# Kernel optimization log

Measured on AMD Instinct MI355X. Metric: run time of the kernel, lower is better.

The kernel has to match this reference:

```python
import math
import jax
import jax.numpy as jnp
from jax import lax

D_MODEL = 2048
BATCH = 4
SEQ = 2048
DEPTH = 1
DEC_BATCH = 128
DEC_SEQ = 1
PAST_LEN = 16384

POOL_WIDTH = D_MODEL // 2
POOL_WINDOWS = (2, 4, 8, 16)
POOL_GROUPS = len(POOL_WINDOWS)
POOL_GROUP_DIM = POOL_WIDTH // POOL_GROUPS
POOL_BUF = max(POOL_WINDOWS) - 1

SSM_WIDTH = D_MODEL // 2
SSM_GROUP_CH = 16
SSM_GROUPS = SSM_WIDTH // SSM_GROUP_CH
SSM_STATE = 64
SSM_DT_MIN = 0.001
SSM_DT_MAX = 0.1

XA_HEADS = 4
XA_HEAD_DIM = D_MODEL // 8
XA_WIDTH = XA_HEADS * XA_HEAD_DIM
XA_SCALE = XA_HEAD_DIM ** -0.5
N_MEM = 256

N_BRANCH = 3
OFF_SSM = POOL_WIDTH
OFF_XA = POOL_WIDTH + SSM_WIDTH
OFF_GATE = POOL_WIDTH + SSM_WIDTH + XA_WIDTH
IN_WIDTH = OFF_GATE + N_BRANCH * D_MODEL

D_FF = 256 * ((8 * D_MODEL // 3 + 255) // 256)
RMS_EPS = 1e-6


def rmsnorm(x, g):
    xf = x.astype(jnp.float32)
    y = xf * lax.rsqrt(jnp.mean(xf * xf, axis=-1, keepdims=True) + RMS_EPS)
    return (y * g.astype(jnp.float32)).astype(x.dtype)


def swiglu(x, w_gate, w_up, w_down):
    return (jax.nn.silu(x @ w_gate) * (x @ w_up)) @ w_down


def multiscale_pool(u, buf, pos, w_grp, scale, w_proj):
    b, l, _ = u.shape
    ext = jnp.concatenate([buf.astype(jnp.float32), u.astype(jnp.float32)], axis=1)
    cs = jnp.concatenate([jnp.zeros_like(ext[:, :1]), jnp.cumsum(ext, axis=1)], axis=1)
    end = cs[:, POOL_BUF + 1:]
    means = []
    for k, w in enumerate(POOL_WINDOWS):
        ch = slice(k * POOL_GROUP_DIM, (k + 1) * POOL_GROUP_DIM)
        start = POOL_BUF + 1 - w
        win_sum = end[..., ch] - cs[:, start:start + l, ch]
        count = jnp.minimum(pos + 1, w).astype(jnp.float32)[None, :, None]
        means.append(win_sum / count)
    diff = jnp.concatenate(means, axis=-1) - ext[:, POOL_BUF:]
    diff = diff.astype(u.dtype).reshape(b, l, POOL_GROUPS, POOL_GROUP_DIM)
    z = jnp.einsum('blgc,gcd->blgd', diff, w_grp).reshape(b, l, POOL_WIDTH) * scale
    return z @ w_proj, ext[:, -POOL_BUF:].astype(buf.dtype)


def _cplx_affine_combine(e1, e2):
    a1r, a1i, b1r, b1i = e1
    a2r, a2i, b2r, b2i = e2
    return (a1r * a2r - a1i * a2i,
            a1r * a2i + a1i * a2r,
            a2r * b1r - a2i * b1i + b2r,
            a2r * b1i + a2i * b1r + b2i)


def s5_ssm(u, h_re, h_im, a_re, a_im, log_step, b_re, b_im, c_re, c_im, d_skip):
    bt, l, _ = u.shape
    f32 = jnp.float32
    uf = u.astype(f32).reshape(bt, l, SSM_GROUPS, SSM_GROUP_CH)
    a_re = a_re.astype(f32)
    a_im = a_im.astype(f32)
    dt = jnp.exp(log_step.astype(f32))[:, None]
    mag = jnp.exp(a_re * dt)
    ang = a_im * dt
    lb_re = mag * jnp.cos(ang)
    lb_im = mag * jnp.sin(ang)
    den = a_re * a_re + a_im * a_im
    n_re = lb_re - 1.0
    f_re = (n_re * a_re + lb_im * a_im) / den
    f_im = (lb_im * a_re - n_re * a_im) / den
    b_re = b_re.astype(f32)
    b_im = b_im.astype(f32)
    bb_re = f_re[..., None] * b_re - f_im[..., None] * b_im
    bb_im = f_re[..., None] * b_im + f_im[..., None] * b_re
    bu_re = jnp.einsum('blgh,gnh->blgn', uf, bb_re)
    bu_im = jnp.einsum('blgh,gnh->blgn', uf, bb_im)
    h_re = h_re.astype(f32)
    h_im = h_im.astype(f32)
    bu_re = bu_re.at[:, 0].add(lb_re * h_re - lb_im * h_im)
    bu_im = bu_im.at[:, 0].add(lb_re * h_im + lb_im * h_re)
    a_seq_re = jnp.broadcast_to(lb_re, (1, l) + lb_re.shape)
    a_seq_im = jnp.broadcast_to(lb_im, (1, l) + lb_im.shape)
    _, _, x_re, x_im = lax.associative_scan(
        _cplx_affine_combine, (a_seq_re, a_seq_im, bu_re, bu_im), axis=1)
    y = (jnp.einsum('blgn,ghn->blgh', x_re, c_re.astype(f32))
         - jnp.einsum('blgn,ghn->blgh', x_im, c_im.astype(f32)))
    y = y.reshape(bt, l, SSM_WIDTH) + d_skip.astype(f32) * uf.reshape(bt, l, SSM_WIDTH)
    return y.astype(u.dtype), x_re[:, -1], x_im[:, -1]


def memory_kv(mem, g_mem, w_mem_k, w_mem_v):
    b, m, _ = mem.shape
    mn = rmsnorm(mem, g_mem)
    k = (mn @ w_mem_k).reshape(b, m, XA_HEADS, XA_HEAD_DIM)
    v = (mn @ w_mem_v).reshape(b, m, XA_HEADS, XA_HEAD_DIM)
    return k, v


def cross_attend(q, mem_k, mem_v, w_o):
    b, l, _ = q.shape
    qh = q.reshape(b, l, XA_HEADS, XA_HEAD_DIM).astype(jnp.float32)
    s = jnp.einsum('blhd,bmhd->bhlm', qh, mem_k.astype(jnp.float32)) * XA_SCALE
    p = jax.nn.softmax(s, axis=-1)
    o = jnp.einsum('bhlm,bmhd->blhd', p, mem_v.astype(jnp.float32)).astype(q.dtype)
    return o.reshape(b, l, XA_WIDTH) @ w_o


def decoder_layer(x, pos, mem_k, mem_v, pool_buf, h_re, h_im, p):
    b, l, _ = x.shape
    h = x + 0.5 * rmsnorm(swiglu(rmsnorm(x, p['g_ff1_pre']), p['w_ff1_gate'], p['w_ff1_up'],
                                  p['w_ff1_down']), p['g_ff1_post'])
    xn = rmsnorm(h, p['g_mix_pre'])
    proj = xn @ p['w_in']
    u_pool, u_ssm, q, gate_logits = jnp.split(proj, [OFF_SSM, OFF_XA, OFF_GATE], axis=-1)
    o_pool, new_buf = multiscale_pool(u_pool, pool_buf, pos, p['w_pool_grp'], p['pool_scale'],
                                      p['w_pool_out'])
    y_ssm, new_re, new_im = s5_ssm(u_ssm, h_re, h_im, p['ssm_a_re'], p['ssm_a_im'], p['ssm_log_step'],
                                   p['ssm_b_re'], p['ssm_b_im'], p['ssm_c_re'], p['ssm_c_im'],
                                   p['ssm_d'])
    g = jax.nn.gelu(y_ssm)
    o_ssm = (g @ p['w_glu_val']) * jax.nn.sigmoid(g @ p['w_glu_gate'])
    o_xa = cross_attend(q, mem_k, mem_v, p['w_xa_out'])
    gates = jax.nn.sigmoid(gate_logits.reshape(b, l, N_BRANCH, D_MODEL))
    merged = gates[:, :, 0] * o_pool + gates[:, :, 1] * o_ssm + gates[:, :, 2] * o_xa
    h = h + rmsnorm(merged @ p['w_out'], p['g_mix_post'])
    h = h + 0.5 * rmsnorm(swiglu(rmsnorm(h, p['g_ff2_pre']), p['w_ff2_gate'], p['w_ff2_up'],
                                  p['w_ff2_down']), p['g_ff2_post'])
    return h, new_buf, new_re, new_im


def setup_inputs(seed: int = 0) -> dict:
    key = jax.random.key(seed)
    keys = jax.random.split(key, 48)
    counter = [0]
    f32 = jnp.float32

    def nk():
        k = keys[counter[0]]
        counter[0] += 1
        return k

    def dense(shape, fan_in):
        return jax.random.normal(nk(), shape, f32) * fan_in ** -0.5

    def gain():
        return 1.0 + 0.02 * jax.random.normal(nk(), (DEPTH, D_MODEL), f32)

    L = DEPTH
    inp = {}
    inp['x_prompt'] = jax.random.normal(nk(), (BATCH, SEQ, D_MODEL), f32)
    inp['x_sample'] = jax.random.normal(nk(), (DEC_BATCH, DEC_SEQ, D_MODEL), f32)
    inp['mem_prompt'] = jax.random.normal(nk(), (BATCH, N_MEM, D_MODEL), f32)
    inp['cache_mem_k'] = jax.random.normal(nk(), (L, DEC_BATCH, N_MEM, XA_HEADS, XA_HEAD_DIM), f32)
    inp['cache_mem_v'] = jax.random.normal(nk(), (L, DEC_BATCH, N_MEM, XA_HEADS, XA_HEAD_DIM), f32)
    inp['state_pool'] = jax.random.normal(nk(), (L, DEC_BATCH, POOL_BUF, POOL_WIDTH), f32)
    inp['state_ssm_re'] = 0.1 * jax.random.normal(nk(), (L, DEC_BATCH, SSM_GROUPS, SSM_STATE), f32)
    inp['state_ssm_im'] = 0.1 * jax.random.normal(nk(), (L, DEC_BATCH, SSM_GROUPS, SSM_STATE), f32)
    inp['g_ff1_pre'] = gain()
    inp['w_ff1_gate'] = dense((L, D_MODEL, D_FF), D_MODEL)
    inp['w_ff1_up'] = dense((L, D_MODEL, D_FF), D_MODEL)
    inp['w_ff1_down'] = dense((L, D_FF, D_MODEL), D_FF)
    inp['g_ff1_post'] = gain()
    inp['g_mix_pre'] = gain()
    inp['w_in'] = dense((L, D_MODEL, IN_WIDTH), D_MODEL)
    inp['w_pool_grp'] = dense((L, POOL_GROUPS, POOL_GROUP_DIM, POOL_GROUP_DIM), POOL_GROUP_DIM)
    inp['pool_scale'] = 1.0 + 0.1 * jax.random.normal(nk(), (L, POOL_WIDTH), f32)
    inp['w_pool_out'] = dense((L, POOL_WIDTH, D_MODEL), POOL_WIDTH)
    inp['ssm_a_re'] = -0.5 * jnp.exp(0.05 * jax.random.normal(nk(), (L, SSM_GROUPS, SSM_STATE), f32))
    n_idx = jnp.arange(SSM_STATE, dtype=f32)[None, None, :]
    inp['ssm_a_im'] = math.pi * n_idx + 0.01 * jax.random.normal(nk(), (L, SSM_GROUPS, SSM_STATE), f32)
    inp['ssm_log_step'] = jax.random.uniform(nk(), (L, SSM_GROUPS), f32,
                                             minval=math.log(SSM_DT_MIN), maxval=math.log(SSM_DT_MAX))
    inp['ssm_b_re'] = dense((L, SSM_GROUPS, SSM_STATE, SSM_GROUP_CH), 2 * SSM_GROUP_CH)
    inp['ssm_b_im'] = dense((L, SSM_GROUPS, SSM_STATE, SSM_GROUP_CH), 2 * SSM_GROUP_CH)
    inp['ssm_c_re'] = dense((L, SSM_GROUPS, SSM_GROUP_CH, SSM_STATE), 2 * SSM_STATE)
    inp['ssm_c_im'] = dense((L, SSM_GROUPS, SSM_GROUP_CH, SSM_STATE), 2 * SSM_STATE)
    inp['ssm_d'] = jax.random.normal(nk(), (L, SSM_WIDTH), f32)
    inp['w_glu_val'] = dense((L, SSM_WIDTH, D_MODEL), SSM_WIDTH)
    inp['w_glu_gate'] = dense((L, SSM_WIDTH, D_MODEL), SSM_WIDTH)
    inp['g_mem'] = gain()
    inp['w_mem_k'] = dense((L, D_MODEL, XA_WIDTH), D_MODEL)
    inp['w_mem_v'] = dense((L, D_MODEL, XA_WIDTH), D_MODEL)
    inp['w_xa_out'] = dense((L, XA_WIDTH, D_MODEL), XA_WIDTH)
    inp['w_out'] = dense((L, D_MODEL, D_MODEL), D_MODEL)
    inp['g_mix_post'] = gain()
    inp['g_ff2_pre'] = gain()
    inp['w_ff2_gate'] = dense((L, D_MODEL, D_FF), D_MODEL)
    inp['w_ff2_up'] = dense((L, D_MODEL, D_FF), D_MODEL)
    inp['w_ff2_down'] = dense((L, D_FF, D_MODEL), D_FF)
    inp['g_ff2_post'] = gain()
    return inp


def reference(x_prompt, x_sample, mem_prompt, cache_mem_k, cache_mem_v, state_pool, state_ssm_re,
              state_ssm_im, g_ff1_pre, w_ff1_gate, w_ff1_up, w_ff1_down, g_ff1_post, g_mix_pre, w_in,
              w_pool_grp, pool_scale, w_pool_out, ssm_a_re, ssm_a_im, ssm_log_step, ssm_b_re, ssm_b_im,
              ssm_c_re, ssm_c_im, ssm_d, w_glu_val, w_glu_gate, g_mem, w_mem_k, w_mem_v, w_xa_out,
              w_out, g_mix_post, g_ff2_pre, w_ff2_gate, w_ff2_up, w_ff2_down, g_ff2_post):
    weights = dict(g_ff1_pre=g_ff1_pre, w_ff1_gate=w_ff1_gate, w_ff1_up=w_ff1_up, w_ff1_down=w_ff1_down,
                   g_ff1_post=g_ff1_post, g_mix_pre=g_mix_pre, w_in=w_in, w_pool_grp=w_pool_grp,
                   pool_scale=pool_scale, w_pool_out=w_pool_out, ssm_a_re=ssm_a_re, ssm_a_im=ssm_a_im,
                   ssm_log_step=ssm_log_step, ssm_b_re=ssm_b_re, ssm_b_im=ssm_b_im, ssm_c_re=ssm_c_re,
                   ssm_c_im=ssm_c_im, ssm_d=ssm_d, w_glu_val=w_glu_val, w_glu_gate=w_glu_gate,
# ... rest of the reference not shown
```

## Files before the change

### kernel.hip

```cpp
#include <hip/hip_runtime.h>
#include <cstdio>
#include <cstdint>

#ifndef MK_SINGLE
#define MK_SINGLE 1
#endif

#define LAS __attribute__((address_space(3)))
typedef unsigned short bf16_t;
typedef short bf16x8 __attribute__((ext_vector_type(8)));
typedef short s16x4 __attribute__((ext_vector_type(4)));
typedef float f32x4 __attribute__((ext_vector_type(4)));
typedef unsigned u32x4 __attribute__((ext_vector_type(4)));
typedef unsigned u32x2 __attribute__((ext_vector_type(2)));

constexpr int DM = 2048, SEQ = 2048, NBAT = 4, MP = NBAT * SEQ, MS = 128, MT = MP + MS, MPAD = 8448, NMT = MPAD / 256;
constexpr int DFF = 5632, NMEM = 256, MEMR = NBAT * NMEM;
constexpr int PW = 1024, GW = 6144;
constexpr float RMS_EPS = 1e-6f;
constexpr int NPHASE = 14;
constexpr int NTHREADS = 512, NWAVES = 8;
constexpr int LDS_BYTES = 147456;

constexpr size_t MiB = (size_t)1 << 20;
constexpr size_t WS_W1GU = 1 * MiB, WS_W1D = 45 * MiB, WS_WIN = 67 * MiB, WS_WPG = 103 * MiB, WS_WPO = 104 * MiB, WS_WGLU = 108 * MiB, WS_WXO = 116 * MiB,
                 WS_WOUT = 120 * MiB, WS_WMKV = 128 * MiB, WS_W2GU = 136 * MiB, WS_W2D = 180 * MiB;
constexpr size_t WS_XN = 202 * MiB, WS_ACT = 235 * MiB, WS_F = 334 * MiB, WS_H = 400 * MiB, WS_UP = 466 * MiB, WS_US = 499 * MiB, WS_Q = 532 * MiB,
                 WS_DIFF = 549 * MiB, WS_Z = 566 * MiB, WS_GS = 583 * MiB, WS_XO = 600 * MiB, WS_MB = 617 * MiB, WS_MEMN = 650 * MiB, WS_KB = 654 * MiB, WS_VT = 656 * MiB,
                 WS_SLAB = 658 * MiB, WS_SLAB7 = 680 * MiB, WS_END = 696 * MiB;
constexpr size_t O_Y = 0, O_MK = 17039360, O_MV = 18087936, O_PP = 19136512, O_SRP = 19197952, O_SIP = 19214336, O_PS = 19230720, O_SRS = 21196800, O_SIS = 21721088;

enum { I_XP = 0, I_XS, I_MEM, I_CK, I_CV, I_SPOOL, I_SRE, I_SIM, I_G1PRE, I_W1G, I_W1U, I_W1D, I_G1POST, I_GMIXPRE, I_WIN, I_WPG, I_PSCALE, I_WPO,
       I_ARE, I_AIM, I_LOGSTEP, I_BRE, I_BIM, I_CRE, I_CIM, I_SSMD, I_WGV, I_WGG, I_GMEM, I_WMK, I_WMV, I_WXO, I_WOUT, I_GMIXPOST, I_G2PRE, I_W2G, I_W2U, I_W2D, I_G2POST, N_IN };

struct Args { const float* in[N_IN]; float* out; unsigned char* ws; int ph_lo, ph_hi; };

#define LDS_WAIT() asm volatile("s_waitcnt lgkmcnt(0)" ::: "memory")
__device__ __forceinline__ unsigned cvt_pk_bf16(float lo, float hi) { unsigned r; asm volatile("v_cvt_pk_bf16_f32 %0, %1, %2" : "=v"(r) : "v"(lo), "v"(hi)); return r; }
__device__ __forceinline__ float bf2f(unsigned short b) { return __uint_as_float(((unsigned)b) << 16); }
__device__ __forceinline__ float wave_sum(float v) {
#pragma unroll
    for (int o = 1; o < 64; o <<= 1) v += __shfl_xor(v, o);
    return v;
}
__device__ __forceinline__ float wave_max(float v) {
#pragma unroll
    for (int o = 1; o < 64; o <<= 1) v = fmaxf(v, __shfl_xor(v, o));
    return v;
}
__device__ __forceinline__ float sigm(float x) { return __builtin_amdgcn_rcpf(1.0f + __expf(-x)); }
__device__ __forceinline__ float gelu_tanh(float x) {
    const float z = 0.7978845608028654f * (x + 0.044715f * x * x * x);
    const float e = __expf(2.0f * z);
    const float th = 1.0f - 2.0f * __builtin_amdgcn_rcpf(e + 1.0f);
    return 0.5f * x * (1.0f + th);
}

__device__ __forceinline__ size_t us_off(size_t row, int c) {
    const int g = c >> 4, w = c & 15;
    return row < (size_t)MP ? ((((row >> 11) * 64 + g) * 2048 + (row & 2047)) * 16 + w) : ((size_t)NBAT * 64 * 2048 * 16 + ((size_t)g * 256 + (row - MP)) * 16 + w);
}
namespace pg8 {
constexpr int BM = 256, BK = 64, HALF = 128, HTB = HALF * BK * 2, STAGE_BYTES = 8 * HTB;
__device__ __forceinline__ int lds_byte(int r, int c) { const int st = (r >> 4) * 2 + (c >> 5), rr = r & 15, cc = c & 31, ob = rr * 64 + cc * 2; return st * 1024 + (ob ^ (((ob >> 9) & 1) << 5)); }
__device__ __forceinline__ void stage_rc(int b, int& R, int& C) { const int st = b / 1024, sb = b % 1024, swz = sb ^ (((sb >> 9) & 1) << 5); R = (st >> 1) * 16 + swz / 64; C = (st & 1) * 32 + (swz % 64) / 2; }
__device__ __forceinline__ int perm32(int rho) { const int n = rho >> 4, i = rho & 15; return 8 * (i >> 2) + 4 * n + (i & 3); }

struct Unit { const char* A; const char* B; int nt, pm, pn, kind, aux; };

__device__ __forceinline__ void tile_of(int L, int nM, int nN, int& pm, int& pn) {
    const int nwg = nM * nN; int wgid = L;
    { const int q = nwg / 8, r = nwg % 8, xcd = wgid % 8, off = wgid / 8; wgid = (xcd < r ? xcd * (q + 1) : r * (q + 1) + (xcd - r) * q) + off; }
    const int nig = 8 * nN, gid = wgid / nig, fm = gid * 8, gsz = (nM - fm) < 8 ? (nM - fm) : 8;
    pm = fm + ((wgid % nig) % gsz); pn = (wgid % nig) / gsz;
}

template <class Epi, class Sched>
__device__ __forceinline__ void gemm_phase(LAS unsigned char* lds, const int lda, const int ldb, const Sched& S, const Epi& E) {
    const int tid = threadIdx.x, wid = __builtin_amdgcn_readfirstlane(tid >> 6), lane = tid & 63, wr = wid >> 2, wc = wid & 3, fr = lane & 15, fq = lane >> 4;
    unsigned voffA[2], voffB[2];
#pragma unroll
    for (int i = 0; i < 2; ++i) { int R, C; stage_rc(tid * 16 + i * 8192, R, C); const int Rb = (R & ~31) + perm32(R & 31);
        voffA[i] = (unsigned)(R * lda + C) * 2u; voffB[i] = (unsigned)(Rb * ldb + C) * 2u; }
    const size_t kstep = (size_t)(BK * 2);
    const size_t hstepA = (size_t)HALF * lda * 2, hstepB = (size_t)HALF * ldb * 2;
    const unsigned ldsw = (unsigned)wid * 1024u;
    const int aoff = lds_byte(wr * 64 + fr, fq * 8), boff = lds_byte(wc * 32 + fr, fq * 8);
#define PG8_SA(b, h) (((b) * 2 + (h)) * HTB)
#define PG8_SB(b, h) ((4 + (b) * 2 + (h)) * HTB)
#define PG8_STAGE(bufoff, gbase, voff) do { _Pragma("unroll") for (int _i = 0; _i < 2; ++_i) \
        __builtin_amdgcn_global_load_lds((const unsigned*)((const char*)(gbase) + (voff)[_i]), (LAS unsigned*)(lds + (bufoff) + ldsw + _i * 8192), 16, 0, 0); } while (0)
#define PG8_LDA(dst, b, h) do { _Pragma("unroll") for (int m = 0; m < 4; ++m) _Pragma("unroll") for (int k = 0; k < 2; ++k) dst[m][k] = *(const LAS bf16x8*)(lds + PG8_SA(b, h) + aoff + m * 2048 + k * 1024); } while (0)
#define PG8_LDB(dst, b, h) do { _Pragma("unroll") for (int n = 0; n < 2; ++n) _Pragma("unroll") for (int k = 0; k < 2; ++k) dst[n][k] = *(const LAS bf16x8*)(lds + PG8_SB(b, h) + boff + n * 2048 + k * 1024); } while (0)
#define PG8_MMA(ai, bj, At, Bt) do { __builtin_amdgcn_s_setprio(3); _Pragma("unroll") for (int m = 0; m < 4; ++m) _Pragma("unroll") for (int n = 0; n < 2; ++n) _Pragma("unroll") for (int k = 0; k < 2; ++k) \
        acc[ai][bj][m][n] = __builtin_amdgcn_mfma_f32_16x16x32_bf16(Bt[n][k], At[m][k], acc[ai][bj][m][n], 0, 0, 0); __builtin_amdgcn_s_setprio(0); } while (0)
#define PG8_WAIT_V(n) asm volatile("s_waitcnt vmcnt(" #n ")" ::: "memory")
#define PG8_WAIT_L(n) asm volatile("s_waitcnt lgkmcnt(" #n ")" ::: "memory")
#define PG8_BAR __builtin_amdgcn_s_barrier()
#define PG8_SCHED __builtin_amdgcn_sched_barrier(0)
    Unit cur, nxt; int ui = 0;
    if (!S.next(0, cur)) return;
    f32x4 acc[2][2][4][2];
#pragma unroll
    for (int a = 0; a < 2; ++a)
#pragma unroll
        for (int b = 0; b < 2; ++b)
#pragma unroll
            for (int m = 0; m < 4; ++m)
#pragma unroll
                for (int n = 0; n < 2; ++n) acc[a][b][m][n] = (f32x4){0.f, 0.f, 0.f, 0.f};
    bf16x8 At[4][2], B0[2][2], B1[2][2];
    const char* cA = cur.A; const char* cB = cur.B;
    PG8_STAGE(PG8_SB(0, 0), cB, voffB); PG8_STAGE(PG8_SB(0, 1), cB + hstepB, voffB); PG8_STAGE(PG8_SA(0, 0), cA, voffA); PG8_STAGE(PG8_SA(0, 1), cA + hstepA, voffA);
    if (wr == 1) PG8_BAR;
    PG8_WAIT_V(2); PG8_BAR;
    PG8_STAGE(PG8_SB(1, 0), cB + kstep, voffB); PG8_STAGE(PG8_SA(1, 0), cA + kstep, voffA); PG8_STAGE(PG8_SB(1, 1), cB + hstepB + kstep, voffB);
    PG8_WAIT_V(6); PG8_BAR;
    for (;;) {
        const bool has_next = S.next(ui + 1, nxt);
        const char* nA = has_next ? nxt.A : cA; const char* nB = has_next ? nxt.B : cB;
        const int nt = cur.nt;
        for (int t = 0; t < nt; t += 2) {
            const bool last = (t == nt - 2);
            const char* a1 = cA + (size_t)(t + 1) * kstep;
            const char* a2 = last ? nA : cA + (size_t)(t + 2) * kstep; const char* b2 = last ? nB : cB + (size_t)(t + 2) * kstep;
            const char* a3 = a2 + kstep; const char* b3 = b2 + kstep;
            PG8_LDB(B0, 0, 0); PG8_LDB(B1, 0, 1); PG8_SCHED; PG8_LDA(At, 0, 0); PG8_STAGE(PG8_SA(1, 1), a1 + hstepA, voffA);
            PG8_WAIT_V(8); PG8_WAIT_L(0); PG8_BAR; PG8_MMA(0, 0, At, B0); PG8_MMA(0, 1, At, B1); PG8_BAR; PG8_SCHED;
            PG8_LDA(At, 0, 1); PG8_STAGE(PG8_SB(0, 0), b2, voffB); PG8_STAGE(PG8_SB(0, 1), b2 + hstepB, voffB); PG8_STAGE(PG8_SA(0, 0), a2, voffA);
            PG8_WAIT_V(8); PG8_WAIT_L(0); PG8_BAR; PG8_MMA(1, 0, At, B0); PG8_MMA(1, 1, At, B1); PG8_BAR; PG8_SCHED;
            PG8_LDB(B0, 1, 0); PG8_LDB(B1, 1, 1); PG8_SCHED; PG8_LDA(At, 1, 0); PG8_STAGE(PG8_SA(0, 1), a2 + hstepA, voffA);
            PG8_WAIT_V(8); PG8_WAIT_L(0); PG8_BAR; PG8_MMA(0, 0, At, B0); PG8_MMA(0, 1, At, B1); PG8_BAR; PG8_SCHED;
            PG8_LDA(At, 1, 1); PG8_STAGE(PG8_SB(1, 0), b3, voffB); PG8_STAGE(PG8_SB(1, 1), b3 + hstepB, voffB); PG8_STAGE(PG8_SA(1, 0), a3, voffA);
            PG8_WAIT_V(8); PG8_WAIT_L(0); PG8_BAR; PG8_MMA(1, 0, At, B0); PG8_MMA(1, 1, At, B1); PG8_BAR; PG8_SCHED;
        }
        if (wr == 0) PG8_BAR;
        E(acc, cur, wr, wc, fr, fq);
        if (!has_next) break;
#pragma unroll
        for (int a = 0; a < 2; ++a)
#pragma unroll
            for (int b = 0; b < 2; ++b)
#pragma unroll
                for (int m = 0; m < 4; ++m)
#pragma unroll
                    for (int n = 0; n < 2; ++n) acc[a][b][m][n] = (f32x4){0.f, 0.f, 0.f, 0.f};
        cur = nxt; cA = nA; cB = nB; ++ui;
        if (wr == 1) PG8_BAR;
    }
    PG8_WAIT_V(0);
    PG8_BAR;
#undef PG8_SA
#undef PG8_SB
#undef PG8_STAGE
#undef PG8_LDA
#undef PG8_LDB
#undef PG8_MMA
#undef PG8_WAIT_V
#undef PG8_WAIT_L
#undef PG8_BAR
#undef PG8_SCHED
}

struct Sched2 {
    const char *A0, *B0; int nM0, nN0, nt0; size_t ta0, tb0, ca0;
    const char *A1, *B1; int nM1, nN1, nt1; size_t ta1, tb1, ca1;
    int G, c;
    __device__ __forceinline__ bool next(int i, Unit& u) const {
        int L = i * G + c; const int n0 = nM0 * nN0, n1 = nM1 * nN1;
        if (L < n0) { int pm, pn; tile_of(L, nM0, nN0, pm, pn); u.A = A0 + (size_t)pm * ta0 + (size_t)pn * ca0; u.B = B0 + (size_t)pn * tb0; u.nt = nt0; u.pm = pm; u.pn = pn; u.kind = 0; u.aux = 0; return true; }
        L -= n0;
        if (L < n1) { int pm, pn; tile_of(L, nM1, nN1, pm, pn); u.A = A1 + (size_t)pm * ta1 + (size_t)pn * ca1; u.B = B1 + (size_t)pn * tb1; u.nt = nt1; u.pm = pm; u.pn = pn; u.kind = 1; u.aux = 0; return true; }
        return false;
    }
};
struct SchedN2 {
    const char *A, *B; int nt; size_t ta, tb; int G, c;
    __device__ __forceinline__ bool next(int i, Unit& u) const {
        const int np = c < 256 ? (256 - c + G - 1) / G : 0;
        if (i < np) { int pm, pn; tile_of(i * G + c, 32, 8, pm, pn); u.A = A + (size_t)pm * ta; u.B = B + (size_t)pn * tb; u.nt = nt; u.pm = pm; u.pn = pn; u.kind = 0; u.aux = 0; return true; }
        const int j = (i - np) * G + c;
        if (j >= 8 * (nt >> 2)) return false;
        const int pn = j & 7, kc = j >> 3;
        u.A = A + (size_t)32 * ta + (size_t)kc * 512; u.B = B + (size_t)pn * tb + (size_t)kc * 512; u.nt = 4; u.pm = 32; u.pn = pn; u.kind = 1; u.aux = kc; return true;
    }
};
struct SchedBr {
    const char *Z, *XO, *GS, *WPO, *WXO, *WGLU; int G, c;
    __device__ __forceinline__ bool next(int i, Unit& u) const {
        const int ns = c < 256 ? (256 - c + G - 1) / G : 0;
        const size_t brow = (size_t)256 * 1024 * 2;
        const bool mini_first = (G == 256) && (c < 128);
        if (mini_first) { if (i == 0) i = 4 * ns; else if (i > 4 * ns) return false; else i -= 1; }
        if (i < 4 * ns) {
            const int s = i >> 2, sub = i & 3; int pm, pn; tile_of(s * G + c, 32, 8, pm, pn);
            const size_t arow = (size_t)pm * 256 * 1024 * 2;
            if (sub == 0) { u.A = Z + arow; u.B = WPO + (size_t)pn * brow; }
            else if (sub == 1) { u.A = XO + arow; u.B = WXO + (size_t)pn * brow; }
            else { u.A = GS + arow; u.B = WGLU + (size_t)(2 * pn + (sub - 2)) * brow; }
            u.nt = 16; u.pm = pm; u.pn = pn; u.kind = sub; u.aux = 0; return true;
        }
        const int j = (i - 4 * ns) * G + c;
        if (j >= 128) return false;
        const int tt = j & 31, kc = j >> 5; const size_t arow = (size_t)32 * 256 * 1024 * 2 + (size_t)kc * 512;
        if (tt < 8) { u.A = Z + arow; u.B = WPO + (size_t)tt * brow + (size_t)kc * 512; }
        else if (tt < 16) { u.A = XO + arow; u.B = WXO + (size_t)(tt - 8) * brow + (size_t)kc * 512; }
        else { u.A = GS + arow; u.B = WGLU + (size_t)(tt - 16) * brow + (size_t)kc * 512; }
        u.nt = 4; u.pm = 32; u.pn = tt; u.kind = 4; u.aux = kc; return true;
    }
};

#define EPI_ARGS const f32x4 (&acc)[2][2][4][2], const Unit& u, int wr, int wc, int fr, int fq
__device__ __forceinline__ u32x4 pack8(const f32x4& a, const f32x4& b) { u32x4 w; w.x = cvt_pk_bf16(a[0], a[1]); w.y = cvt_pk_bf16(a[2], a[3]); w.z = cvt_pk_bf16(b[0], b[1]); w.w = cvt_pk_bf16(b[2], b[3]); return w; }

__device__ __forceinline__ size_t frag_off(int tile, int ai, int m, int bj, int wr, int wc, int fr, int fq) {
    return ((size_t)tile * 16 + (size_t)((ai * 4 + m) * 2 + bj)) * 4096 + (size_t)(((wr * 4 + wc) * 64 + fq * 16 + fr) * 8);
}
struct EpiUp {
    bf16_t* ACT; float* outK; float* outV; bf16_t* KB; bf16_t* VT;
    __device__ __forceinline__ void operator()(EPI_ARGS) const {
        if (u.kind == 0) {
            const int row0 = u.pm * 256 + wr * 64 + fr, a0 = u.pn * 128 + wc * 32 + 8 * fq;
#pragma unroll
            for (int ai = 0; ai < 2; ++ai)
#pragma unroll
                for (int m = 0; m < 4; ++m) {
                    f32x4 v0, v1;
#pragma unroll
                    for (int j = 0; j < 4; ++j) { const float g0 = acc[ai][0][m][0][j], g1 = acc[ai][0][m][1][j];
                        v0[j] = g0 * sigm(g0) * acc[ai][1][m][0][j]; v1[j] = g1 * sigm(g1) * acc[ai][1][m][1][j]; }
                    *(u32x4*)(ACT + (size_t)(row0 + ai * 128 + m * 16) * DFF + a0) = pack8(v0, v1);
                }
        } else {
            const int row0 = u.pm * 256 + wr * 64 + fr;
#pragma unroll
            for (int ai = 0; ai < 2; ++ai)
#pragma unroll
                for (int m = 0; m < 4; ++m) {
                    const int r = row0 + ai * 128 + m * 16;
#pragma unroll
                    for (int bj = 0; bj < 2; ++bj) {
                        const int c0 = u.pn * 256 + bj * 128 + wc * 32 + 8 * fq;
                        const f32x4 v0 = acc[ai][bj][m][0], v1 = acc[ai][bj][m][1];
                        if (u.pn < 4) {
                            float* o = outK + (size_t)r * 1024 + c0; *(f32x4*)o = v0; *(f32x4*)(o + 4) = v1;
                            *(u32x4*)(KB + (size_t)r * 1024 + c0) = pack8(v0, v1);
                        } else {
                            const int cc = c0 - 1024;
                            float* o = outV + (size_t)r * 1024 + cc; *(f32x4*)o = v0; *(f32x4*)(o + 4) = v1;
                            const u32x4 w = pack8(v0, v1);
                            bf16_t* vt = VT + ((size_t)((r >> 8) * 4 + (cc >> 8)) * 256 + (cc & 255)) * 256 + (r & 255);
                            vt[0 * 256] = (bf16_t)(w.x & 0xffff); vt[1 * 256] = (bf16_t)(w.x >> 16); vt[2 * 256] = (bf16_t)(w.y & 0xffff); vt[3 * 256] = (bf16_t)(w.y >> 16);
                            vt[4 * 256] = (bf16_t)(w.z & 0xffff); vt[5 * 256] = (bf16_t)(w.z >> 16); vt[6 * 256] = (bf16_t)(w.w & 0xffff); vt[7 * 256] = (bf16_t)(w.w >> 16);
                        }
                    }
                }
        }
    }
};
struct EpiF32 {
    float* F; float* SLAB;
    __device__ __forceinline__ void operator()(EPI_ARGS) const {
        if (u.kind == 0) {
            const int row0 = u.pm * 256 + wr * 64 + fr;
#pragma unroll
            for (int ai = 0; ai < 2; ++ai)
// ... 556 lines not shown
        for (int j = 0; j < 16; ++j) { const float pj = __shfl(sc[i], 4 * j); o += vv[j] * pj; }
    }
    if (kh == 1) {
        if (epoch > 1u) while (flag[4] != epoch - 1u) __builtin_amdgcn_s_sleep(1);
        *(LAS f32x4*)(xch + 4 * lane) = o; if (lane == 0) { xch[256] = mx; xch[257] = sum; }
        LDS_WAIT();
        __builtin_amdgcn_fence(__ATOMIC_RELEASE, "workgroup");
        if (lane == 0) *flag = epoch;
    } else {
        while (*flag != epoch) __builtin_amdgcn_s_sleep(1);
        __builtin_amdgcn_fence(__ATOMIC_ACQUIRE, "workgroup");
        const volatile LAS float* xv = xch;
        const float mB = xv[256], lB = xv[257];
        f32x4 oB; oB[0] = xv[4 * lane]; oB[1] = xv[4 * lane + 1]; oB[2] = xv[4 * lane + 2]; oB[3] = xv[4 * lane + 3];
        const float M = fmaxf(mx, mB), fa = __expf(mx - M), fb = __expf(mB - M);
        const float inv = 1.0f / (sum * fa + lB * fb);
        o = (o * fa + oB * fb) * inv;
        u32x2 w; w.x = cvt_pk_bf16(o[0], o[1]); w.y = cvt_pk_bf16(o[2], o[3]);
        *(u32x2*)(XO + (size_t)(MP + b) * 1024 + hd * 256 + 4 * lane) = w;
        if (lane == 0) flag[4] = epoch;
    }
}

#define XB_TMO      128
#define XB_XCNT(j)  (256  + 64 * (j))
#define XB_XSUB(j)  (1280 + 64 * (j))
#define XB_XGEN(j)  (2304 + 64 * (j))
#define XB_TOP      3328
#define XB_TOPGEN   3392
#define XCD_BAR_WORDS 3456
#define XB_SPIN_CAP (1u << 18)
__device__ __forceinline__ unsigned xb_ld(unsigned* p)              { return __hip_atomic_load(p, __ATOMIC_RELAXED, __HIP_MEMORY_SCOPE_AGENT); }
__device__ __forceinline__ unsigned xb_add(unsigned* p, unsigned v) { return __hip_atomic_fetch_add(p, v, __ATOMIC_RELAXED, __HIP_MEMORY_SCOPE_AGENT); }
__device__ __forceinline__ unsigned xb_xcc_id() { return (unsigned)__builtin_amdgcn_s_getreg((3 << 11) | 20) & 0xFu; }
#define XB_SPIN(cond, bar) do { unsigned _sp = 0; while (cond) { __builtin_amdgcn_s_sleep(1); \
    if ((++_sp & 255u) == 0u) { if (xb_ld(&(bar)[XB_TMO])) break; if (_sp > XB_SPIN_CAP) { atomicAdd(&(bar)[XB_TMO], 1u); break; } } } } while (0)
struct XcdBarrier { unsigned* bar; unsigned x; volatile LAS unsigned* st; };
__device__ __forceinline__ XcdBarrier xcd_barrier_post(unsigned* bar, volatile LAS unsigned* st) {
    XcdBarrier b; b.bar = bar; b.x = xb_xcc_id(); b.st = st;
    if (threadIdx.x == 0) (void)xb_add(&bar[XB_XCNT(b.x)], 1u);
    return b;
}
__device__ __forceinline__ void xcd_barrier_complete(unsigned* bar, unsigned x, unsigned& nloc, unsigned& nx) {
    const unsigned G = gridDim.x * gridDim.y * gridDim.z;
    unsigned sum, cnt, mine, sp = 0u;
    for (;;) {
        sum = 0u; cnt = 0u; mine = 0u;
#pragma unroll
        for (unsigned j = 0; j < 16; ++j) { const unsigned c = xb_ld(&bar[XB_XCNT(j)]); sum += c; cnt += (c > 0u) ? 1u : 0u; mine = (j == x) ? c : mine; }
        if (sum == G) break;
        __builtin_amdgcn_s_sleep(1);
        if ((++sp & 255u) == 0u) { if (xb_ld(&bar[XB_TMO])) break; if (sp > XB_SPIN_CAP) { atomicAdd(&bar[XB_TMO], 1u); break; } }
    }
    nloc = mine > 0u ? mine : 1u; nx = cnt > 0u ? cnt : 1u;
}
__device__ __forceinline__ void xcd_barrier(const XcdBarrier& b) {
    asm volatile("s_waitcnt vmcnt(0)" ::: "memory");
    __syncthreads();
    if (threadIdx.x == 0) {
        unsigned* bar = b.bar;
        __builtin_amdgcn_s_waitcnt(0);
        unsigned nloc = b.st[0], nx = b.st[1];
        if (nloc == 0u) { xcd_barrier_complete(bar, b.x, nloc, nx); b.st[0] = nloc; b.st[1] = nx; }
        const unsigned old = xb_add(&bar[XB_XSUB(b.x)], 1u);
        const unsigned gen = old / nloc;
        if (old + 1u == (gen + 1u) * nloc) {
            __builtin_amdgcn_fence(__ATOMIC_RELEASE, "agent");
            asm volatile("s_waitcnt vmcnt(0)" ::: "memory");
            const unsigned og = xb_add(&bar[XB_TOP], 1u);
            const unsigned tg = og / nx;
            if (og + 1u == (tg + 1u) * nx) xb_add(&bar[XB_TOPGEN], 1u);
            else XB_SPIN(xb_ld(&bar[XB_TOPGEN]) == tg, bar);
            xb_add(&bar[XB_XGEN(b.x)], 1u);
            __builtin_amdgcn_fence(__ATOMIC_ACQUIRE, "agent");
            asm volatile("s_waitcnt vmcnt(0)" ::: "memory");
        } else {
            asm volatile("buffer_inv sc1" ::: "memory");
            XB_SPIN(xb_ld(&bar[XB_XGEN(b.x)]) == gen, bar);
            asm volatile("s_waitcnt vmcnt(0)" ::: "memory");
        }
    }
    __syncthreads();
}
constexpr int MISC_OFF = LDS_BYTES - 128;
constexpr size_t CTL_ZERO_BYTES = 65536;
constexpr int CW_BAR = 1024;

__global__ void __launch_bounds__(NTHREADS, 2) mk_fwd(Args args) {
    extern __shared__ __attribute__((aligned(16))) unsigned char lds_raw[];
    LAS unsigned char* lds = (LAS unsigned char*)lds_raw;
    const int tid = threadIdx.x, lane = tid & 63, wave = __builtin_amdgcn_readfirstlane(tid >> 6);
    const int G = gridDim.x, bx = blockIdx.x;
    const int gw = bx * NWAVES + wave, ngw = G * NWAVES;
    const int gtid = bx * NTHREADS + tid, ngt = G * NTHREADS;
    unsigned char* ws = args.ws;
    const float* const* in = args.in;
    float* out = args.out;
    bf16_t* W1GU = (bf16_t*)(ws + WS_W1GU); bf16_t* W1D = (bf16_t*)(ws + WS_W1D); bf16_t* WIN = (bf16_t*)(ws + WS_WIN); bf16_t* WPG = (bf16_t*)(ws + WS_WPG);
    bf16_t* WPO = (bf16_t*)(ws + WS_WPO); bf16_t* WGLU = (bf16_t*)(ws + WS_WGLU); bf16_t* WXO = (bf16_t*)(ws + WS_WXO); bf16_t* WOUT = (bf16_t*)(ws + WS_WOUT);
    bf16_t* WMKV = (bf16_t*)(ws + WS_WMKV); bf16_t* W2GU = (bf16_t*)(ws + WS_W2GU); bf16_t* W2D = (bf16_t*)(ws + WS_W2D);
    bf16_t* XN = (bf16_t*)(ws + WS_XN); bf16_t* ACT = (bf16_t*)(ws + WS_ACT); bf16_t* GT = (bf16_t*)(ws + WS_ACT); float* F = (float*)(ws + WS_F); float* H = (float*)(ws + WS_H);
    float* UP = (float*)(ws + WS_UP); float* US = (float*)(ws + WS_US); bf16_t* Q = (bf16_t*)(ws + WS_Q); bf16_t* DIFF = (bf16_t*)(ws + WS_DIFF); bf16_t* WPO2 = (bf16_t*)(ws + WS_Z); bf16_t* WPGS = (bf16_t*)(ws + WS_Z + 8 * MiB); bf16_t* WPGO = (bf16_t*)(ws + WS_Z + 12 * MiB);
    bf16_t* GS = (bf16_t*)(ws + WS_GS); bf16_t* XO = (bf16_t*)(ws + WS_XO); bf16_t* MB = (bf16_t*)(ws + WS_MB); bf16_t* MEMN = (bf16_t*)(ws + WS_MEMN);
    bf16_t* KB = (bf16_t*)(ws + WS_KB); bf16_t* VT = (bf16_t*)(ws + WS_VT); float* SLAB = (float*)(ws + WS_SLAB); float* SLAB7 = (float*)(ws + WS_SLAB7);
    const int lo = args.ph_lo, hi = args.ph_hi;
    LAS float* scr = (LAS float*)(lds + wave * 16640);
    constexpr int IT_GU = (DM / 64) * (DFF / 64), IT_D = IT_GU, IT_IN = (DM / 64) * (9216 / 64), IT_IN_P0 = 2816, IT_PG = 16, IT_1K2K = (1024 / 64) * (2048 / 64), IT_2K1K = IT_1K2K, IT_OUT = 32 * 32;
#define TAIL_BEGIN(units) { const int busy_ = (units) % G; if (bx >= busy_) { const int tw = (bx - busy_) * NWAVES + wave, ntw = (G - busy_) * NWAVES;
#define TAIL_END } }
#if MK_SINGLE
    for (int i = tid; i < LDS_BYTES / 16; i += NTHREADS) ((LAS u32x4*)lds)[i] = (u32x4){0u, 0u, 0u, 0u};
    __syncthreads();
    const XcdBarrier xbar = xcd_barrier_post((unsigned*)ws + CW_BAR, (volatile LAS unsigned*)(lds + MISC_OFF) + 8);
#define GRID_BAR() xcd_barrier(xbar)
#else
#define GRID_BAR() do { } while (0)
#endif
#define IN(k) (lo <= (k) && (k) < hi)
#define SEAM(k) do { if (IN(k) && IN((k) + 1)) GRID_BAR(); } while (0)

    if (IN(0)) {
        constexpr int NITEMS = 2 * IT_GU + IT_IN_P0 + 2 * IT_2K1K;
        for (int it = gw; it < NITEMS; it += ngw) {
            int r = it;
            if (cvt_mat(r, in[I_W1G], DM, DFF, W1GU, 1, 0, scr, lane)) continue;
            if (cvt_mat(r, in[I_W1U], DM, DFF, W1GU, 1, 128, scr, lane)) continue;
            if (cvt_mat(r, in[I_WMK], DM, 1024, WMKV, 0, 0, scr, lane)) continue;
            if (cvt_mat(r, in[I_WMV], DM, 1024, WMKV, 0, 1024, scr, lane)) continue;
            cvt_mat(r, in[I_WIN], DM, 9216, WIN, 0, 0, scr, lane);
        }
        for (int m = gw; m < MT; m += ngw) rms_row_bf16(xrow_ptr(in[I_XP], in[I_XS], m), in[I_G1PRE], XN + (size_t)m * DM, lane);
        for (int m = gw; m < MEMR; m += ngw) rms_row_bf16(in[I_MEM] + (size_t)m * DM, in[I_GMEM], MEMN + (size_t)m * DM, lane);
    }
    SEAM(0);
    if (IN(1)) {
        pg8::Sched2 S; S.A0 = (const char*)XN; S.B0 = (const char*)W1GU; S.nM0 = NMT; S.nN0 = 2 * DFF / 256; S.nt0 = DM / 64; S.ta0 = (size_t)256 * DM * 2; S.tb0 = (size_t)256 * DM * 2; S.ca0 = 0;
        S.A1 = (const char*)MEMN; S.B1 = (const char*)WMKV; S.nM1 = MEMR / 256; S.nN1 = 8; S.nt1 = DM / 64; S.ta1 = (size_t)256 * DM * 2; S.tb1 = (size_t)256 * DM * 2; S.ca1 = 0; S.G = G; S.c = bx;
        pg8::EpiUp E; E.ACT = ACT; E.outK = out + O_MK; E.outV = out + O_MV; E.KB = KB; E.VT = VT;
        pg8::gemm_phase(lds, DM, DM, S, E);
        TAIL_BEGIN(NMT * (2 * DFF / 256) + (MEMR / 256) * 8)
            for (int it = tw; it < IT_D + (IT_IN - IT_IN_P0); it += ntw) { int r = it;
                if (cvt_mat<64>(r, in[I_W1D], DFF, DM, W1D, 0, 0, scr, lane)) continue;
                r += IT_IN_P0; cvt_mat<64>(r, in[I_WIN], DM, 9216, WIN, 0, 0, scr, lane); }
        TAIL_END
    }
    SEAM(1);
    if (IN(2)) {
        pg8::SchedN2 S; S.A = (const char*)ACT; S.B = (const char*)W1D; S.nt = DFF / 64; S.ta = (size_t)256 * DFF * 2; S.tb = (size_t)256 * DFF * 2; S.G = G; S.c = bx;
        pg8::EpiF32 E; E.F = F; E.SLAB = SLAB;
        pg8::gemm_phase(lds, DFF, DFF, S, E);
        TAIL_BEGIN(256 + 8 * (DFF / 256))
            constexpr int NIT = 2 * IT_1K2K;
            for (int it = tw; it < NIT; it += ntw) {
                int r = it;
                if (cvt_mat<64>(r, in[I_WPO], 1024, DM, WPO2, 0, 0, scr, lane, DM)) continue;
                cvt_mat<64>(r, in[I_WXO], 1024, DM, WXO, 0, 0, scr, lane);
            }
            for (int q = tw * 64 + lane; q < 4 * 256 * 32; q += ntw * 64) {
                const int row = q >> 5, d0 = (q & 31) * 8; const float* wp = in[I_WPG] + (size_t)row * 256 + d0; const float* sp = in[I_PSCALE] + (row >> 8) * 256 + d0;
                *(u32x4*)(WPGS + (size_t)row * DM + d0) = pg8::pack8(*(const f32x4*)wp * *(const f32x4*)sp, *(const f32x4*)(wp + 4) * *(const f32x4*)(sp + 4));
            }
        TAIL_END
    }
    SEAM(2);
    if (IN(3)) { rowop_sample<0>(bx, G, wave, lane, lds, SLAB, DFF / 256, in[I_XS], H, in[I_G1POST], in[I_GMIXPRE], XN, nullptr);
        rowop<0>(gw, ngw, lane, F, SLAB, DFF / 256, in[I_XP], in[I_XS], H, in[I_G1POST], in[I_GMIXPRE], XN, nullptr); }
    SEAM(3);
    if (IN(4)) {
        pg8::Sched2 S; S.A0 = (const char*)XN; S.B0 = (const char*)WIN; S.nM0 = NMT; S.nN0 = 36; S.nt0 = DM / 64; S.ta0 = (size_t)256 * DM * 2; S.tb0 = (size_t)256 * DM * 2; S.ca0 = 0;
        S.A1 = (const char*)WPO2; S.B1 = (const char*)WPGS; S.nM1 = 8; S.nN1 = 4; S.nt1 = 4; S.ta1 = (size_t)256 * DM * 2; S.tb1 = (size_t)256 * DM * 2; S.ca1 = 512; S.G = G; S.c = bx;
        pg8::EpiIn E; E.UP = UP; E.US = US; E.Q = Q; E.G = GT; E.WPGO = WPGO;
        pg8::gemm_phase(lds, DM, DM, S, E);
        TAIL_BEGIN(NMT * 36)
            constexpr int NIT = 2 * IT_1K2K + IT_OUT + IT_GU;
            for (int it = tw; it < NIT; it += ntw) {
                int r = it;
                if (cvt_mat<64>(r, in[I_WGV], 1024, DM, WGLU, 1, 0, scr, lane)) continue;
                if (cvt_mat<64>(r, in[I_WGG], 1024, DM, WGLU, 1, 128, scr, lane)) continue;
                if (cvt_mat<64>(r, in[I_WOUT], DM, DM, WOUT, 0, 0, scr, lane)) continue;
                cvt_mat<64>(r, in[I_W2G], DM, DFF, W2GU, 1, 0, scr, lane);
            }
        TAIL_END
    }
    SEAM(4);
    if (IN(5)) {
        LAS unsigned* MISCW = (LAS unsigned*)(lds + MISC_OFF);
        if (wave < SSM_NW) {
            volatile LAS unsigned* flags = (volatile LAS unsigned*)MISCW + 16;
            unsigned epoch = 1;
            for (int un = bx; un < NBAT * 64; un += G, ++epoch) ssm_prompt_unit(un >> 6, un & 63, US, GS, out + O_SRP, out + O_SIP, in, lds, flags, epoch, wave, lane);
            for (int un = bx * SSM_NW + wave; un < 64 * 8; un += G * SSM_NW) ssm_sample_unit(un >> 3, un & 7, US, GS, in[I_SRE], in[I_SIM], out + O_SRS, out + O_SIS, in, lds, wave, lane);
        } else {
            const int pr = (wave - 4) >> 1, kh = (wave - 4) & 1;
            LAS float* xch = (LAS float*)(lds + 98304 + pr * 2048);
            unsigned epoch = 1;
            for (int un = bx * 2 + pr; un < MS * 4; un += G * 2, ++epoch)
                attn_sample_half(un >> 2, un & 3, kh, (un * 5) & 7, Q, in[I_CK], in[I_CV], XO, xch, (volatile LAS unsigned*)MISCW + 24 + pr, epoch, lane);
        }
        pool_steal(bx, G, MISCW + 26, lane, UP, in[I_SPOOL], DIFF, out + O_PP, out + O_PS);
        __syncthreads();
        for (int un = bx; un < NBAT * 4 * 16; un += G) attn_prompt_unit(un >> 6, (un >> 4) & 3, un & 15, Q, KB, VT, XO, lds, tid, wave, lane);
    }
    SEAM(5);
    if (IN(7)) {
        pg8::SchedBr S; S.Z = (const char*)DIFF; S.XO = (const char*)XO; S.GS = (const char*)GS; S.WPO = (const char*)WPGO; S.WXO = (const char*)WXO; S.WGLU = (const char*)WGLU; S.G = G; S.c = bx;
        pg8::EpiBr E; E.MG = F; E.MB = MB; E.G = GT; E.SLAB7 = SLAB7;
        pg8::gemm_phase(lds, 1024, 1024, S, E);
        TAIL_BEGIN(256 + 128)
            for (int it = tw; it < IT_GU / 2; it += ntw) { int r = it; cvt_mat<64>(r, in[I_W2U], DM, DFF, W2GU, 1, 128, scr, lane); }
        TAIL_END
    }
    SEAM(7);
    if (IN(8)) {
        for (int idx = gtid; idx < MS * 256; idx += ngt) {
            const int r = idx >> 8, c0 = (idx & 255) * 8, bt = c0 >> 7, wi = c0 & 127;
            f32x4 po[2] = {}, xa[2] = {}, va[2] = {}, ga[2] = {};
#pragma unroll
            for (int kc = 0; kc < 4; ++kc) { const float* sr = SLAB7 + ((size_t)kc * 128 + r) * 8192;
#pragma unroll
                for (int q = 0; q < 2; ++q) { po[q] += *(const f32x4*)(sr + c0 + 4 * q); xa[q] += *(const f32x4*)(sr + 2048 + c0 + 4 * q);
                    va[q] += *(const f32x4*)(sr + 4096 + bt * 256 + wi + 4 * q); ga[q] += *(const f32x4*)(sr + 4096 + bt * 256 + 128 + wi + 4 * q); } }
            const bf16_t* gr = GT + pg8::frag_off(32 * 24 + (c0 >> 8), 0, (r >> 4) & 3, (c0 >> 7) & 1, (r >> 6) & 1, (c0 >> 5) & 3, r & 15, (c0 >> 3) & 3);
            f32x4 g0a, g0b, g1a, g1b, g2a, g2b; pg8::unpack8(*(const u32x4*)gr, g0a, g0b); pg8::unpack8(*(const u32x4*)(gr + (size_t)8 * 65536), g1a, g1b); pg8::unpack8(*(const u32x4*)(gr + (size_t)16 * 65536), g2a, g2b);
            f32x4 o0, o1;
#pragma unroll
            for (int j = 0; j < 4; ++j) { o0[j] = g0a[j] * po[0][j] + g2a[j] * xa[0][j] + g1a[j] * va[0][j] * sigm(ga[0][j]); o1[j] = g0b[j] * po[1][j] + g2b[j] * xa[1][j] + g1b[j] * va[1][j] * sigm(ga[1][j]); }
            *(u32x4*)(MB + (size_t)(MP + r) * DM + c0) = pg8::pack8(o0, o1);
        }
    }
    SEAM(8);
    if (IN(9)) {
        pg8::SchedN2 S; S.A = (const char*)MB; S.B = (const char*)WOUT; S.nt = DM / 64; S.ta = (size_t)256 * DM * 2; S.tb = (size_t)256 * DM * 2; S.G = G; S.c = bx;
        pg8::EpiF32 E; E.F = F; E.SLAB = SLAB;
        pg8::gemm_phase(lds, DM, DM, S, E);
        TAIL_BEGIN(256 + 8 * (DM / 256))
            for (int it = IT_GU / 2 + tw; it < IT_GU; it += ntw) { int r = it; cvt_mat<64>(r, in[I_W2U], DM, DFF, W2GU, 1, 128, scr, lane); }
        TAIL_END
    }
    SEAM(9);
    if (IN(10)) { rowop_sample<1>(bx, G, wave, lane, lds, SLAB, DM / 256, nullptr, H, in[I_GMIXPOST], in[I_G2PRE], XN, nullptr);
        rowop<1>(gw, ngw, lane, F, SLAB, DM / 256, nullptr, nullptr, H, in[I_GMIXPOST], in[I_G2PRE], XN, nullptr); }
    SEAM(10);
    if (IN(11)) {
        pg8::Sched2 S; S.A0 = (const char*)XN; S.B0 = (const char*)W2GU; S.nM0 = NMT; S.nN0 = 2 * DFF / 256; S.nt0 = DM / 64; S.ta0 = (size_t)256 * DM * 2; S.tb0 = (size_t)256 * DM * 2; S.ca0 = 0;
        S.A1 = nullptr; S.B1 = nullptr; S.nM1 = 0; S.nN1 = 0; S.nt1 = 0; S.ta1 = 0; S.tb1 = 0; S.ca1 = 0; S.G = G; S.c = bx;
        pg8::EpiUp E; E.ACT = ACT; E.outK = nullptr; E.outV = nullptr; E.KB = nullptr; E.VT = nullptr;
        pg8::gemm_phase(lds, DM, DM, S, E);
        TAIL_BEGIN(NMT * (2 * DFF / 256))
            for (int it = tw; it < IT_D; it += ntw) { int r = it; cvt_mat<64>(r, in[I_W2D], DFF, DM, W2D, 0, 0, scr, lane); }
        TAIL_END
    }
    SEAM(11);
    if (IN(12)) {
        pg8::SchedN2 S; S.A = (const char*)ACT; S.B = (const char*)W2D; S.nt = DFF / 64; S.ta = (size_t)256 * DFF * 2; S.tb = (size_t)256 * DFF * 2; S.G = G; S.c = bx;
        pg8::EpiF32 E; E.F = F; E.SLAB = SLAB;
        pg8::gemm_phase(lds, DFF, DFF, S, E);
    }
    SEAM(12);
    if (IN(13)) { rowop_sample<2>(bx, G, wave, lane, lds, SLAB, DFF / 256, nullptr, H, in[I_G2POST], nullptr, nullptr, out + O_Y);
        rowop<2>(gw, ngw, lane, F, SLAB, DFF / 256, nullptr, nullptr, H, in[I_G2POST], nullptr, nullptr, out + O_Y); }
#undef IN
#undef SEAM
#undef GRID_BAR
#undef TAIL_BEGIN
#undef TAIL_END
}

extern "C" void kernel_launch(void* const* d_in, const int* in_sizes, int n_in, void* d_out, int out_size, void* d_ws, size_t ws_size, hipStream_t stream) {
    static int grid = 0;
    if (grid == 0) {
        if (n_in != N_IN || ws_size < WS_END) { fprintf(stderr, "kernel_launch: expected %d inputs and >= %zu bytes of workspace; got %d, %zu\n", (int)N_IN, (size_t)WS_END, n_in, ws_size); grid = -1; return; }
        int dev = 0, cus = 0, per_cu = 0;
        (void)hipGetDevice(&dev);
        (void)hipDeviceGetAttribute(&cus, hipDeviceAttributeMultiprocessorCount, dev);
        if (hipFuncSetAttribute((const void*)mk_fwd, hipFuncAttributeMaxDynamicSharedMemorySize, LDS_BYTES) != hipSuccess) { fprintf(stderr, "kernel_launch: hipFuncSetAttribute failed\n"); grid = -1; return; }
        if (hipOccupancyMaxActiveBlocksPerMultiprocessor(&per_cu, (const void*)mk_fwd, NTHREADS, LDS_BYTES) != hipSuccess || per_cu < 1) { fprintf(stderr, "kernel_launch: occupancy query says %d\n", per_cu); per_cu = 1; }
        (void)hipGetLastError();
        grid = cus;
        if (grid > cus * per_cu) grid = cus * per_cu;
    }
    if (grid < 0) return;
    Args a{};
    for (int i = 0; i < N_IN; ++i) a.in[i] = (const float*)d_in[i];
    a.out = (float*)d_out; a.ws = (unsigned char*)d_ws;
#if MK_SINGLE
    a.ph_lo = 0; a.ph_hi = NPHASE;
    if (hipMemsetAsync(d_ws, 0, CTL_ZERO_BYTES, stream) != hipSuccess) { fprintf(stderr, "kernel_launch: hipMemsetAsync failed\n"); return; }
    hipLaunchKernelGGL(mk_fwd, dim3(grid), dim3(NTHREADS), LDS_BYTES, stream, a);
#else
    for (int p = 0; p < NPHASE; ++p) {
        a.ph_lo = p; a.ph_hi = p + 1;
        hipLaunchKernelGGL(mk_fwd, dim3(grid), dim3(NTHREADS), LDS_BYTES, stream, a);
    }
#endif
}
```

Before: 1.669 ms.

## Replace grid barrier before out-projection with counter wait for decode mini-tiles

Measured after the change: 1.663 ms. Within noise of the previous version (-0.4%).

```diff
diff --git a/kernel.hip b/kernel.hip
--- a/kernel.hip
+++ b/kernel.hip
@@ -92,7 +92,7 @@
         __builtin_amdgcn_global_load_lds((const unsigned*)((const char*)(gbase) + (voff)[_i]), (LAS unsigned*)(lds + (bufoff) + ldsw + _i * 8192), 16, 0, 0); } while (0)
 #define PG8_LDA(dst, b, h) do { _Pragma("unroll") for (int m = 0; m < 4; ++m) _Pragma("unroll") for (int k = 0; k < 2; ++k) dst[m][k] = *(const LAS bf16x8*)(lds + PG8_SA(b, h) + aoff + m * 2048 + k * 1024); } while (0)
 #define PG8_LDB(dst, b, h) do { _Pragma("unroll") for (int n = 0; n < 2; ++n) _Pragma("unroll") for (int k = 0; k < 2; ++k) dst[n][k] = *(const LAS bf16x8*)(lds + PG8_SB(b, h) + boff + n * 2048 + k * 1024); } while (0)
-#define PG8_MMA(ai, bj, At, Bt) do { __builtin_amdgcn_s_setprio(3); _Pragma("unroll") for (int m = 0; m < 4; ++m) _Pragma("unroll") for (int n = 0; n < 2; ++n) _Pragma("unroll") for (int k = 0; k < 2; ++k) \
+#define PG8_MMA(ai, bj, At, Bt) do { __builtin_amdgcn_s_setprio(1); _Pragma("unroll") for (int m = 0; m < 4; ++m) _Pragma("unroll") for (int n = 0; n < 2; ++n) _Pragma("unroll") for (int k = 0; k < 2; ++k) \
         acc[ai][bj][m][n] = __builtin_amdgcn_mfma_f32_16x16x32_bf16(Bt[n][k], At[m][k], acc[ai][bj][m][n], 0, 0, 0); __builtin_amdgcn_s_setprio(0); } while (0)
 #define PG8_WAIT_V(n) asm volatile("s_waitcnt vmcnt(" #n ")" ::: "memory")
 #define PG8_WAIT_L(n) asm volatile("s_waitcnt lgkmcnt(" #n ")" ::: "memory")
@@ -175,13 +175,22 @@
     }
 };
 struct SchedN2 {
-    const char *A, *B; int nt; size_t ta, tb; int G, c;
+    const char *A, *B; int nt; size_t ta, tb; int G, c; bool minis;
     __device__ __forceinline__ bool next(int i, Unit& u) const {
         const int np = c < 256 ? (256 - c + G - 1) / G : 0;
         if (i < np) { int pm, pn; tile_of(i * G + c, 32, 8, pm, pn); u.A = A + (size_t)pm * ta; u.B = B + (size_t)pn * tb; u.nt = nt; u.pm = pm; u.pn = pn; u.kind = 0; u.aux = 0; return true; }
+        if (!minis) return false;
         const int j = (i - np) * G + c;
         if (j >= 8 * (nt >> 2)) return false;
         const int pn = j & 7, kc = j >> 3;
+        u.A = A + (size_t)32 * ta + (size_t)kc * 512; u.B = B + (size_t)pn * tb + (size_t)kc * 512; u.nt = 4; u.pm = 32; u.pn = pn; u.kind = 1; u.aux = kc; return true;
+    }
+};
+struct SchedMini {
+    const char *A, *B; int nt; size_t ta, tb; int c;
+    __device__ __forceinline__ bool next(int i, Unit& u) const {
+        if (i != 0 || c >= 8 * (nt >> 2)) return false;
+        const int pn = c & 7, kc = c >> 3;
         u.A = A + (size_t)32 * ta + (size_t)kc * 512; u.B = B + (size_t)pn * tb + (size_t)kc * 512; u.nt = 4; u.pm = 32; u.pn = pn; u.kind = 1; u.aux = kc; return true;
     }
 };
@@ -904,9 +913,15 @@
     }
     __syncthreads();
 }
+__device__ __forceinline__ void wait_count(unsigned* ctr, unsigned target) {
+    if (threadIdx.x == 0) { unsigned sp = 0; while (xb_ld(ctr) < target) { __builtin_amdgcn_s_sleep(1); if (++sp > (1u << 22)) break; }
+        __builtin_amdgcn_fence(__ATOMIC_ACQUIRE, "agent"); asm volatile("s_waitcnt vmcnt(0)" ::: "memory"); }
+    __syncthreads();
+}
 constexpr int MISC_OFF = LDS_BYTES - 128;
 constexpr size_t CTL_ZERO_BYTES = 65536;
 constexpr int CW_BAR = 1024;
+constexpr int CW_P8 = 9216;
 
 __global__ void __launch_bounds__(NTHREADS, 2) mk_fwd(Args args) {
     extern __shared__ __attribute__((aligned(16))) unsigned char lds_raw[];
@@ -968,7 +983,7 @@
     }
     SEAM(1);
     if (IN(2)) {
-        pg8::SchedN2 S; S.A = (const char*)ACT; S.B = (const char*)W1D; S.nt = DFF / 64; S.ta = (size_t)256 * DFF * 2; S.tb = (size_t)256 * DFF * 2; S.G = G; S.c = bx;
+        pg8::SchedN2 S; S.A = (const char*)ACT; S.B = (const char*)W1D; S.nt = DFF / 64; S.ta = (size_t)256 * DFF * 2; S.tb = (size_t)256 * DFF * 2; S.G = G; S.c = bx; S.minis = true;
         pg8::EpiF32 E; E.F = F; E.SLAB = SLAB;
         pg8::gemm_phase(lds, DFF, DFF, S, E);
         TAIL_BEGIN(256 + 8 * (DFF / 256))
@@ -1047,14 +1062,23 @@
             f32x4 o0, o1;
 #pragma unroll
             for (int j = 0; j < 4; ++j) { o0[j] = g0a[j] * po[0][j] + g2a[j] * xa[0][j] + g1a[j] * va[0][j] * sigm(ga[0][j]); o1[j] = g0b[j] * po[1][j] + g2b[j] * xa[1][j] + g1b[j] * va[1][j] * sigm(ga[1][j]); }
-            *(u32x4*)(MB + (size_t)(MP + r) * DM + c0) = pg8::pack8(o0, o1);
-        }
-    }
-    SEAM(8);
-    if (IN(9)) {
-        pg8::SchedN2 S; S.A = (const char*)MB; S.B = (const char*)WOUT; S.nt = DM / 64; S.ta = (size_t)256 * DM * 2; S.tb = (size_t)256 * DM * 2; S.G = G; S.c = bx;
-        pg8::EpiF32 E; E.F = F; E.SLAB = SLAB;
-        pg8::gemm_phase(lds, DM, DM, S, E);
+            { const u32x4 w_ = pg8::pack8(o0, o1); void* p_ = MB + (size_t)(MP + r) * DM + c0;
+              asm volatile("s_nop 0\n\tglobal_store_dwordx4 %0, %1, off sc1\n\ts_nop 1" :: "v"(p_), "v"(w_) : "memory"); }
+        }
+        asm volatile("s_waitcnt vmcnt(0)" ::: "memory");
+        __syncthreads();
+        if (tid == 0) (void)xb_add((unsigned*)ws + CW_P8, 1u);
+        {
+            pg8::SchedN2 S; S.A = (const char*)MB; S.B = (const char*)WOUT; S.nt = DM / 64; S.ta = (size_t)256 * DM * 2; S.tb = (size_t)256 * DM * 2; S.G = G; S.c = bx; S.minis = false;
+            pg8::EpiF32 E; E.F = F; E.SLAB = SLAB;
+            pg8::gemm_phase(lds, DM, DM, S, E);
+        }
+        if (bx < 8 * (DM / 256)) {
+            wait_count((unsigned*)ws + CW_P8, (unsigned)G);
+            pg8::SchedMini S; S.A = (const char*)MB; S.B = (const char*)WOUT; S.nt = DM / 64; S.ta = (size_t)256 * DM * 2; S.tb = (size_t)256 * DM * 2; S.c = bx;
+            pg8::EpiF32 E; E.F = F; E.SLAB = SLAB;
+            pg8::gemm_phase(lds, DM, DM, S, E);
+        }
         TAIL_BEGIN(256 + 8 * (DM / 256))
             for (int it = IT_GU / 2 + tw; it < IT_GU; it += ntw) { int r = it; cvt_mat<64>(r, in[I_W2U], DM, DFF, W2GU, 1, 128, scr, lane); }
         TAIL_END
@@ -1074,7 +1098,7 @@
     }
     SEAM(11);
     if (IN(12)) {
-        pg8::SchedN2 S; S.A = (const char*)ACT; S.B = (const char*)W2D; S.nt = DFF / 64; S.ta = (size_t)256 * DFF * 2; S.tb = (size_t)256 * DFF * 2; S.G = G; S.c = bx;
+        pg8::SchedN2 S; S.A = (const char*)ACT; S.B = (const char*)W2D; S.nt = DFF / 64; S.ta = (size_t)256 * DFF * 2; S.tb = (size_t)256 * DFF * 2; S.G = G; S.c = bx; S.minis = true;
         pg8::EpiF32 E; E.F = F; E.SLAB = SLAB;
         pg8::gemm_phase(lds, DFF, DFF, S, E);
     }
```
